# Kernel tuning notes

Measured on AMD Instinct MI355X. Metric: run time of the kernel, lower is better.

## Reference

```python
import math
import jax
import jax.numpy as jnp
from jax import lax
import numpy as np

D_MODEL = 1024
BATCH = 2
SEQ = 16384
DEPTH = 2

GRID_W = 64
CTX_LEN = 256
QBLK = 128
EPS = 1e-6
NEG_INF = -1e30
ROPE_DIM = 64
ROPE_BASE = 10000.0
N_MOD = 9
FFN_DIM = 2816
FFN_RES = 0.5
N_BRANCH = 3

DIFF_D = 64
DIFF_HEADS = D_MODEL // (2 * DIFF_D)
DIFF_V = 2 * DIFF_D
WIN_HEAD_DIM = 64
WIN_Q_HEADS = D_MODEL // WIN_HEAD_DIM
WIN_KV_HEADS = WIN_Q_HEADS // 4
WIN_GROUP = WIN_Q_HEADS // WIN_KV_HEADS
WINDOW = 128
WIN_SCALE = WIN_HEAD_DIM ** -0.5
MLA_HEADS = D_MODEL // 128
MLA_Q_RANK = 384
MLA_KV_RANK = 256
MLA_NOPE = 128
MLA_ROPE = ROPE_DIM
MLA_V = 128
MLA_SCALE = (MLA_NOPE + MLA_ROPE) ** -0.5

MIX_SPLITS = (
    DIFF_HEADS * 2 * DIFF_D,
    DIFF_HEADS * 2 * DIFF_D,
    DIFF_HEADS * DIFF_V,
    WIN_Q_HEADS * WIN_HEAD_DIM,
    WIN_KV_HEADS * WIN_HEAD_DIM,
    WIN_KV_HEADS * WIN_HEAD_DIM,
    MLA_Q_RANK,
    MLA_KV_RANK,
    MLA_ROPE,
    N_BRANCH * D_MODEL,
)
MIX_IN = sum(MIX_SPLITS)
MIX_CUTS = tuple(int(v) for v in np.cumsum(MIX_SPLITS)[:-1])


def rms_norm(x, g):
    xf = x.astype(jnp.float32)
    y = xf * lax.rsqrt(jnp.mean(xf * xf, axis=-1, keepdims=True) + EPS)
    return (y * g.astype(jnp.float32)).astype(x.dtype)


def modulate(x, shift, scale):
    return x * (1 + scale) + shift


def swiglu(x, w_in, w_out):
    a, b = jnp.split(x @ w_in, 2, axis=-1)
    return (jax.nn.silu(a) * b) @ w_out


def ffn_sublayer(t, shift, scale, gate, g_pre, g_post, w_in, w_out):
    y = swiglu(modulate(rms_norm(t, g_pre), shift, scale), w_in, w_out)
    return t + FFN_RES * gate * rms_norm(y, g_post)


def axial_rope_tables(n):
    rows = n // GRID_W
    row = jnp.repeat(jnp.arange(rows), GRID_W).astype(jnp.float32)
    col = jnp.tile(jnp.arange(GRID_W), rows).astype(jnp.float32)
    quarter = ROPE_DIM // 4
    inv_freq = 1.0 / (ROPE_BASE ** (jnp.arange(quarter, dtype=jnp.float32) / quarter))
    ang_r = row[:, None] * inv_freq
    ang_c = col[:, None] * inv_freq
    return (jnp.cos(ang_r), jnp.sin(ang_r), jnp.cos(ang_c), jnp.sin(ang_c))


def apply_rope2d(x, tabs):
    cr, sr, cc, sc = (t.reshape((1, t.shape[0]) + (1,) * (x.ndim - 3) + (t.shape[1],)) for t in tabs)
    xf = x.astype(jnp.float32)
    r1, r2, c1, c2 = jnp.split(xf, 4, axis=-1)
    out = jnp.concatenate([r1 * cr - r2 * sr, r2 * cr + r1 * sr,
                           c1 * cc - c2 * sc, c2 * cc + c1 * sc], axis=-1)
    return out.astype(x.dtype)


def maybe_rope(t, tabs):
    return t if tabs is None else apply_rope2d(t, tabs)


def project(hm, w_in):
    return jnp.split(hm @ w_in, MIX_CUTS, axis=-1)


def mixer_kv(parts, kv_norm_g, w_ukv, tabs):
    B, N = parts[0].shape[:2]
    a_k = maybe_rope(parts[1].reshape(B, N, DIFF_HEADS, 2, DIFF_D), tabs)
    a_v = parts[2].reshape(B, N, DIFF_HEADS, DIFF_V)
    b_k = maybe_rope(parts[4].reshape(B, N, WIN_KV_HEADS, WIN_HEAD_DIM), tabs)
    b_v = parts[5].reshape(B, N, WIN_KV_HEADS, WIN_HEAD_DIM)
    kv = (rms_norm(parts[7], kv_norm_g) @ w_ukv).reshape(B, N, MLA_HEADS, MLA_NOPE + MLA_V)
    c_kr = maybe_rope(parts[8], tabs)
    return (a_k, a_v, b_k, b_v, kv[..., :MLA_NOPE], c_kr, kv[..., MLA_NOPE:])


def mixer_q(parts, q_norm_g, w_uq, tabs):
    B, N = parts[0].shape[:2]
    a_q = maybe_rope(parts[0].reshape(B, N, DIFF_HEADS, 2, DIFF_D), tabs)
    b_q = maybe_rope(parts[3].reshape(B, N, WIN_KV_HEADS, WIN_GROUP, WIN_HEAD_DIM), tabs)
    q = (rms_norm(parts[6], q_norm_g) @ w_uq).reshape(B, N, MLA_HEADS, MLA_NOPE + MLA_ROPE)
    return (a_q, b_q, q[..., :MLA_NOPE], maybe_rope(q[..., MLA_NOPE:], tabs))


def diff_attend(q, k, v, lam):
    s = jnp.einsum('bqhnd,bkhnd->bhnqk', q, k, preferred_element_type=jnp.float32) / math.sqrt(DIFF_D)
    p = jax.nn.softmax(s, axis=-1)
    a = p[:, :, 0] - lam * p[:, :, 1]
    return jnp.einsum('bhqk,bkhe->bqhe', a.astype(v.dtype), v)


def sink_attend(q, segments, sink):
    B, Q = q.shape[:2]
    scores = []
    for k, v, mask in segments:
        s = jnp.einsum('bqhgd,bkhd->bhgqk', q, k, preferred_element_type=jnp.float32) * WIN_SCALE
        scores.append(s if mask is None else jnp.where(mask, s, NEG_INF))
    sink_col = jnp.broadcast_to(sink.astype(jnp.float32).reshape(1, WIN_KV_HEADS, WIN_GROUP, 1, 1),
                                (B, WIN_KV_HEADS, WIN_GROUP, Q, 1))
    p = jax.nn.softmax(jnp.concatenate(scores + [sink_col], axis=-1), axis=-1)
    outs = []
    start = 0
    for k, v, _ in segments:
        n = k.shape[1]
        outs.append(jnp.einsum('bhgqk,bkhd->bqhgd', p[..., start:start + n].astype(v.dtype), v))
        start += n
    return sum(outs[1:], outs[0])


def mla_attend(q_nope, q_rope, k_nope, k_rope, v):
    s = (jnp.einsum('bqhd,bkhd->bhqk', q_nope, k_nope, preferred_element_type=jnp.float32)
         + jnp.einsum('bqhr,bkr->bhqk', q_rope, k_rope, preferred_element_type=jnp.float32)) * MLA_SCALE
    p = jax.nn.softmax(s, axis=-1)
    return jnp.einsum('bhqk,bkhd->bqhd', p.astype(v.dtype), v)


def sweep_query_blocks(attend, qs, extra=()):
    S = qs[0].shape[1]
    nblk = S // QBLK
    blocks = tuple(jnp.moveaxis(q.reshape((q.shape[0], nblk, QBLK) + q.shape[2:]), 1, 0) for q in qs)
    out = lax.map(lambda xs: attend(*xs), blocks + tuple(extra))
    out = jnp.moveaxis(out, 0, 1)
    return out.reshape((out.shape[0], S) + out.shape[3:])


def band_blocks(t):
    B, S = t.shape[:2]
    nblk = S // QBLK
    tp = jnp.pad(t, [(0, 0), (QBLK, QBLK)] + [(0, 0)] * (t.ndim - 2))
    tp = tp.reshape((B, nblk + 2, QBLK) + t.shape[2:])
    band = jnp.concatenate([tp[:, :-2], tp[:, 1:-1], tp[:, 2:]], axis=2)
    return jnp.moveaxis(band, 1, 0)


def mix_latent(q, kv_lat, kv_ctx, lam, sink, band_mask, key_valid):
    a_q, b_q, c_qn, c_qr = q
    a_k, a_v, b_k, b_v, c_kn, c_kr, c_v = kv_lat
    ca_k, ca_v, cb_k, cb_v, cc_kn, cc_kr, cc_v = kv_ctx
    cat = lambda u, w: jnp.concatenate([u, w], axis=1)
    ka, va = cat(a_k, ca_k), cat(a_v, ca_v)
    ya = sweep_query_blocks(lambda qb: diff_attend(qb, ka, va, lam), (a_q,))
    yb = sweep_query_blocks(
        lambda qb, kb, vb, kvd: sink_attend(qb, ((kb, vb, band_mask & kvd[None, :]), (cb_k, cb_v, None)), sink),
        (b_q,), (band_blocks(b_k), band_blocks(b_v), key_valid))
    kn, kr, vc = cat(c_kn, cc_kn), cat(c_kr, cc_kr), cat(c_v, cc_v)
    yc = sweep_query_blocks(lambda qn, qr: mla_attend(qn, qr, kn, kr, vc), (c_qn, c_qr))
    return ya, yb, yc


def mix_context(q, kv_ctx, lam, sink):
    a_q, b_q, c_qn, c_qr = q
    a_k, a_v, b_k, b_v, c_kn, c_kr, c_v = kv_ctx
    ya = diff_attend(a_q, a_k, a_v, lam)
    yb = sink_attend(b_q, ((b_k, b_v, None),), sink)
    yc = mla_attend(c_qn, c_qr, c_kn, c_kr, c_v)
    return ya, yb, yc


def merge_branches(ya, yb, yc, gates, subln_g, lambda_init, branch_w, w_out):
    B, N = ya.shape[:2]
    ya = (rms_norm(ya, subln_g) * (1.0 - lambda_init)).reshape(B, N, DIFF_HEADS * DIFF_V)
    yb = yb.reshape(B, N, WIN_Q_HEADS * WIN_HEAD_DIM)
    yc = yc.reshape(B, N, MLA_HEADS * MLA_V)
    ga, gb, gc = jnp.split(jax.nn.sigmoid(gates), N_BRANCH, axis=-1)
    merged = ga * (ya @ branch_w[0]) + gb * (yb @ branch_w[1]) + gc * (yc @ branch_w[2])
    return merged @ w_out


def setup_inputs(seed: int = 0) -> dict:
    key = jax.random.key(seed)
    ks = jax.random.split(key, 19)
    nrm = lambda k, shape, scale: scale * jax.random.normal(k, shape, jnp.float32)
    return {
        'x': nrm(ks[0], (BATCH, SEQ, D_MODEL), 1.0),
        'c': nrm(ks[1], (BATCH, D_MODEL), 1.0),
        'ctx': nrm(ks[2], (BATCH, CTX_LEN, D_MODEL), 1.0),
        'c_ctx': nrm(ks[3], (D_MODEL,), 1.0),
        'ada_w': nrm(ks[4], (DEPTH, D_MODEL, N_MOD * D_MODEL), 0.3 * D_MODEL ** -0.5),
        'ada_b': nrm(ks[5], (DEPTH, N_MOD * D_MODEL), 0.02),
        'norm_g': 1.0 + nrm(ks[6], (DEPTH, 6, D_MODEL), 0.02),
        'ffn_w_in': nrm(ks[7], (DEPTH, 2, D_MODEL, 2 * FFN_DIM), D_MODEL ** -0.5),
        'ffn_w_out': nrm(ks[8], (DEPTH, 2, FFN_DIM, D_MODEL), FFN_DIM ** -0.5),
        'mix_w_in': nrm(ks[9], (DEPTH, D_MODEL, MIX_IN), D_MODEL ** -0.5),
        'diff_lambda': nrm(ks[10], (DEPTH, 4, DIFF_D), 0.1),
        'diff_subln_g': 1.0 + nrm(ks[11], (DEPTH, DIFF_V), 0.02),
        'win_sink': nrm(ks[12], (DEPTH, WIN_Q_HEADS), 0.5),
        'mla_q_norm_g': 1.0 + nrm(ks[13], (DEPTH, MLA_Q_RANK), 0.02),
        'mla_kv_norm_g': 1.0 + nrm(ks[14], (DEPTH, MLA_KV_RANK), 0.02),
        'mla_w_uq': nrm(ks[15], (DEPTH, MLA_Q_RANK, MLA_HEADS * (MLA_NOPE + MLA_ROPE)), MLA_Q_RANK ** -0.5),
        'mla_w_ukv': nrm(ks[16], (DEPTH, MLA_KV_RANK, MLA_HEADS * (MLA_NOPE + MLA_V)), MLA_KV_RANK ** -0.5),
        'branch_w': nrm(ks[17], (DEPTH, N_BRANCH, D_MODEL, D_MODEL), D_MODEL ** -0.5),
        'mix_w_out': nrm(ks[18], (DEPTH, D_MODEL, D_MODEL), D_MODEL ** -0.5),
    }


def reference(x, c, ctx, c_ctx, ada_w, ada_b, norm_g, ffn_w_in, ffn_w_out, mix_w_in,
              diff_lambda, diff_subln_g, win_sink, mla_q_norm_g, mla_kv_norm_g,
              mla_w_uq, mla_w_ukv, branch_w, mix_w_out):
    B, S, _ = x.shape
    tabs = axial_rope_tables(S)
    nblk = S // QBLK
    qq = jnp.arange(QBLK)[:, None]
    kk = jnp.arange(3 * QBLK)[None, :]
    band_mask = jnp.abs(kk - QBLK - qq) <= WINDOW
    kpos = jnp.arange(nblk)[:, None] * QBLK - QBLK + kk
    key_valid = (kpos >= 0) & (kpos < S)
    silu_c = jax.nn.silu(c)[:, None, :]
    silu_cc = jax.nn.silu(c_ctx)
    h = ctx
    for l in range(DEPTH):
        last = l == DEPTH - 1
        lambda_init = 0.8 - 0.6 * math.exp(-0.3 * l)
        mx = jnp.split(silu_c @ ada_w[l] + ada_b[l], N_MOD, axis=-1)
        mc = jnp.split(silu_cc @ ada_w[l] + ada_b[l], N_MOD, axis=-1)
        g = norm_g[l]
        dl = diff_lambda[l].astype(jnp.float32)
# ... rest of the reference not shown
```

## Files before the change

kernel.hip:

```cpp
#include <hip/hip_runtime.h>
#include <hip/hip_cooperative_groups.h>
#include <cstdio>
#include <cstdint>
#include <cmath>
namespace cg = cooperative_groups;

typedef unsigned short u16;
using bf16x8 = __attribute__((ext_vector_type(8))) short;
using f32x16 = __attribute__((ext_vector_type(16))) float;
using u32x4 = __attribute__((ext_vector_type(4))) unsigned;
using u32x2 = __attribute__((ext_vector_type(2))) unsigned;
using f32x4 = __attribute__((ext_vector_type(4))) float;
#define GAS __attribute__((address_space(1)))
#define GP(T, p) (reinterpret_cast<GAS T*>(reinterpret_cast<uintptr_t>(p)))
#define GPC(T, p) (reinterpret_cast<const GAS T*>(reinterpret_cast<uintptr_t>(p)))
typedef __bf16 bf2_t __attribute__((ext_vector_type(2)));
typedef float f2_t __attribute__((ext_vector_type(2)));
#define DI __device__ __forceinline__
#define MFMA(a, b, c) __builtin_amdgcn_mfma_f32_32x32x16_bf16((a), (b), (c), 0, 0, 0)

constexpr int DM = 1024, NB = 2, SEQ = 16384, CTX = 256, DEPTH = 2;
constexpr int MB = SEQ + CTX;
constexpr int MT = NB * MB;
constexpr int FFN = 2816;
constexpr int MIXIN = 8384, NPROJ = 5312;
constexpr float EPS = 1e-6f;
constexpr float LOG2E = 1.4426950408889634f;

constexpr size_t SZ_WIN = (size_t)2 * FFN * DM * 2;
constexpr size_t SZ_WOUT = (size_t)DM * FFN * 2;
constexpr size_t O_WIN = 0;
constexpr size_t O_WOUT = O_WIN + 2 * SZ_WIN;
constexpr size_t O_WMIX = O_WOUT + 2 * SZ_WOUT;
constexpr size_t O_WUQ = O_WMIX + (size_t)MIXIN * DM * 2;
constexpr size_t O_WUKV = O_WUQ + (size_t)1536 * 384 * 2;
constexpr size_t O_WBR = O_WUKV + (size_t)2048 * 256 * 2;
constexpr size_t O_WMO = O_WBR + (size_t)3 * DM * DM * 2;
constexpr size_t O_MODS = O_WMO + (size_t)DM * DM * 2;
constexpr size_t O_ROPE = O_MODS + (size_t)DEPTH * 3 * 9216 * 4;
constexpr size_t O_LAM = O_ROPE + 2 * 256 * 16 * 4;
constexpr size_t O_BAR = O_LAM + 256;
constexpr size_t O_TCTX = O_BAR + 16384;
constexpr size_t O_U = O_TCTX + (size_t)NB * CTX * DM * 4;
constexpr size_t O_RX = O_U + (size_t)MT * DM * 2;
constexpr size_t O_ACT = O_RX;
constexpr size_t O_Y = O_ACT + (size_t)MT * FFN * 2;
constexpr size_t END_FFN = O_Y + (size_t)MT * DM * 4;
constexpr size_t SZ1 = (size_t)MB * DM * 2;
constexpr size_t SZQ = (size_t)MB * 256 * 2;
constexpr size_t O_QA = O_RX;
constexpr size_t O_KA = O_QA + SZ1;
constexpr size_t O_VAT = O_KA + SZ1;
constexpr size_t O_QB = O_VAT + SZ1;
constexpr size_t O_KB = O_QB + SZ1;
constexpr size_t O_VBT = O_KB + SZQ;
constexpr size_t O_CQ = O_VBT + SZQ;
constexpr size_t O_CKV = O_CQ + (size_t)MB * 384 * 2;
constexpr size_t O_KR = O_CKV + SZQ;
constexpr size_t O_QC = O_KR + (size_t)MB * 64 * 2;
constexpr size_t O_KCN = O_QC + (size_t)MB * 1536 * 2;
constexpr size_t O_VCT = O_KCN + SZ1;
constexpr size_t O_YA = O_VCT + SZ1;
constexpr size_t END_MIX = O_YA + 3 * SZ1;
constexpr size_t O_SG = O_QA;
constexpr size_t O_MERGED = O_QB;
constexpr size_t O_YO = O_KCN;
constexpr size_t WS_NEED = END_MIX > END_FFN ? END_MIX : END_FFN;

struct Params {
  const float* in[19];
  float* out;
  char* ws;
  float inv_freq[16];
  float linit[2];
  int pad[2];
};

DI int otid() { int t = threadIdx.x; asm volatile("" : "+v"(t)); return t; }
DI char* ows(const Params& P) {
  const unsigned long long w = reinterpret_cast<unsigned long long>(P.ws);
  unsigned lo = __builtin_amdgcn_readfirstlane((unsigned)w), hi = __builtin_amdgcn_readfirstlane((unsigned)(w >> 32));
  asm volatile("" : "+s"(lo), "+s"(hi));
  return reinterpret_cast<char*>(((unsigned long long)hi << 32) | lo);
}
DI const char* uptr(const void* p) {
  const unsigned long long w = reinterpret_cast<unsigned long long>(p);
  const unsigned lo = __builtin_amdgcn_readfirstlane((unsigned)w), hi = __builtin_amdgcn_readfirstlane((unsigned)(w >> 32));
  return reinterpret_cast<const char*>(((unsigned long long)hi << 32) | lo);
}
DI int crow(int i, int h) { return (i & 3) + 8 * (i >> 2) + 4 * h; }
DI unsigned pk2(float a, float b) { f2_t v = {a, b}; bf2_t r = __builtin_convertvector(v, bf2_t); return __builtin_bit_cast(unsigned, r); }
DI float bflo(unsigned x) { return __uint_as_float(x << 16); }
DI float bfhi(unsigned x) { return __uint_as_float(x & 0xffff0000u); }
DI float wave_sum(float v) {
#pragma unroll
  for (int o = 32; o > 0; o >>= 1) v += __shfl_xor(v, o);
  return v;
}
DI float xhalf_max(float v) {
  auto rr = __builtin_amdgcn_permlane32_swap(__float_as_uint(v), __float_as_uint(v), false, false);
  return fmaxf(__uint_as_float(rr[0]), __uint_as_float(rr[1]));
}
DI float xhalf_sum(float v) {
  auto rr = __builtin_amdgcn_permlane32_swap(__float_as_uint(v), __float_as_uint(v), false, false);
  return __uint_as_float(rr[0]) + __uint_as_float(rr[1]);
}
DI float vmax3(float a, float b, float c) { float r; asm("v_max3_f32 %0, %1, %2, %3" : "=v"(r) : "v"(a), "v"(b), "v"(c)); return r; }
DI float sigmoidf_(float x) { return __builtin_amdgcn_rcpf(1.f + __builtin_amdgcn_exp2f(-LOG2E * x)); }
DI void st_bf16_tile(const f32x16& c, u16* dst, int h) {
#pragma unroll
  for (int q = 0; q < 4; ++q) {
    u32x2 v; v.x = pk2(c[4 * q], c[4 * q + 1]); v.y = pk2(c[4 * q + 2], c[4 * q + 3]);
    *GP(u32x2, dst + 8 * q + 4 * h) = v;
  }
}
DI void st_bf16_tile_vt(const f32x16& c, u16* dst, int h) {
#pragma unroll
  for (int q = 0; q < 4; ++q) {
    u32x2 v; v.x = pk2(c[4 * q], c[4 * q + 1]); v.y = pk2(c[4 * q + 2], c[4 * q + 3]);
    *GP(u32x2, dst + 16 * (q >> 1) + 8 * h + 4 * (q & 1)) = v;
  }
}
DI void st_f32_tile(const f32x16& c, float* dst, int h) {
#pragma unroll
  for (int q = 0; q < 4; ++q) {
    f32x4 v = {c[4 * q], c[4 * q + 1], c[4 * q + 2], c[4 * q + 3]};
    *GP(f32x4, dst + 8 * q + 4 * h) = v;
  }
}
DI void rope_tile(f32x16& c, const float* __restrict__ rope, int idx, int h) {
  const float* cp = rope + idx * 16 + 4 * h;
  const float* sp = cp + 256 * 16;
  const f32x4 c0 = *GPC(f32x4, cp), c1 = *GPC(f32x4, cp + 8);
  const f32x4 s0 = *GPC(f32x4, sp), s1 = *GPC(f32x4, sp + 8);
#define ROPE1(i, CS, SN) { const float x1 = c[i], x2 = c[(i) + 8]; c[i] = x1 * (CS) - x2 * (SN); c[(i) + 8] = x2 * (CS) + x1 * (SN); }
  ROPE1(0, c0.x, s0.x) ROPE1(1, c0.y, s0.y) ROPE1(2, c0.z, s0.z) ROPE1(3, c0.w, s0.w)
  ROPE1(4, c1.x, s1.x) ROPE1(5, c1.y, s1.y) ROPE1(6, c1.z, s1.z) ROPE1(7, c1.w, s1.w)
#undef ROPE1
}

template <bool TRANS>
DI void gemm_kloop(const u16* __restrict__ A, int lda, const u16* __restrict__ W, int ldw, int K, f32x16 (&acc)[2][2], char* lds) {
  const int tid = otid(), lane = tid & 63, wid = tid >> 6, r = lane & 31, h = lane >> 5;
  const int wm = wid >> 1, wn = wid & 1;
  const int lrow = tid >> 3, lkc = tid & 7;
  const unsigned voa = (unsigned)(lrow * lda + lkc * 8) * 2u, vob = (unsigned)(lrow * ldw + lkc * 8) * 2u;
  const char* Ab = reinterpret_cast<const char*>(A);
  const char* Wb = reinterpret_cast<const char*>(W);
  const int soff0 = lrow * 128 + ((lkc ^ ((lrow >> 1) & 7)) << 4);
  u32x4 ra0, ra1, ra2, ra3, rb0, rb1, rb2, rb3, rc0, rc1, rc2, rc3, rd0, rd1, rd2, rd3;
#define GLOAD(A0, A1, A2, A3, B0, B1, B2, B3, k0)                                \
  {                                                                              \
    const char* pa_ = Ab + (long)(k0) * 2;                                       \
    const char* pw_ = Wb + (long)(k0) * 2;                                       \
    A0 = *GPC(u32x4, pa_ + voa);                                                 \
    A1 = *GPC(u32x4, pa_ + (long)64 * lda + voa);                                \
    A2 = *GPC(u32x4, pa_ + (long)128 * lda + voa);                               \
    A3 = *GPC(u32x4, pa_ + (long)192 * lda + voa);                               \
    B0 = *GPC(u32x4, pw_ + vob);                                                 \
    B1 = *GPC(u32x4, pw_ + (long)64 * ldw + vob);                                \
    B2 = *GPC(u32x4, pw_ + (long)128 * ldw + vob);                               \
    B3 = *GPC(u32x4, pw_ + (long)192 * ldw + vob);                               \
  }
#define SSTORE(A0, A1, A2, A3, B0, B1, B2, B3, bufi)                             \
  {                                                                              \
    char* sb = lds + (bufi) * 32768 + soff0;                                     \
    *reinterpret_cast<u32x4*>(sb) = A0;                                          \
    *reinterpret_cast<u32x4*>(sb + 4096) = A1;                                   \
    *reinterpret_cast<u32x4*>(sb + 8192) = A2;                                   \
    *reinterpret_cast<u32x4*>(sb + 12288) = A3;                                  \
    *reinterpret_cast<u32x4*>(sb + 16384) = B0;                                  \
    *reinterpret_cast<u32x4*>(sb + 16384 + 4096) = B1;                           \
    *reinterpret_cast<u32x4*>(sb + 16384 + 8192) = B2;                           \
    *reinterpret_cast<u32x4*>(sb + 16384 + 12288) = B3;                          \
  }
#define SET0 ra0, ra1, ra2, ra3, rb0, rb1, rb2, rb3
#define SET1 rc0, rc1, rc2, rc3, rd0, rd1, rd2, rd3
#define GL(...) GLOAD(__VA_ARGS__)
#define SS(...) SSTORE(__VA_ARGS__)
  const int KT = K >> 6;
  const int xr = (r >> 1) & 7;
  const int aoff = (wm * 64 + r) * 128, boff = 16384 + (wn * 64 + r) * 128;
#define COMPUTE(bufi)                                                                                                              \
  {                                                                                                                                \
    const char* buf = lds + (bufi) * 32768;                                                                                        \
    bf16x8 a0n, a1n, b0n, b1n;                                                                                                     \
    {                                                                                                                              \
      const int co = (h ^ xr) << 4;                                                                                                \
      a0n = *reinterpret_cast<const bf16x8*>(buf + aoff + co); a1n = *reinterpret_cast<const bf16x8*>(buf + aoff + 4096 + co);     \
      b0n = *reinterpret_cast<const bf16x8*>(buf + boff + co); b1n = *reinterpret_cast<const bf16x8*>(buf + boff + 4096 + co);     \
    }                                                                                                                              \
    _Pragma("unroll") for (int s = 0; s < 4; ++s) {                                                                                \
      const bf16x8 a0 = a0n, a1 = a1n, b0 = b0n, b1 = b1n;                                                                         \
      if (s < 3) {                                                                                                                 \
        const int co = ((2 * (s + 1) + h) ^ xr) << 4;                                                                              \
        a0n = *reinterpret_cast<const bf16x8*>(buf + aoff + co); a1n = *reinterpret_cast<const bf16x8*>(buf + aoff + 4096 + co);   \
        b0n = *reinterpret_cast<const bf16x8*>(buf + boff + co); b1n = *reinterpret_cast<const bf16x8*>(buf + boff + 4096 + co);   \
      }                                                                                                                            \
      if (TRANS) {                                                                                                                 \
        acc[0][0] = MFMA(a0, b0, acc[0][0]); acc[0][1] = MFMA(a0, b1, acc[0][1]);                                                  \
        acc[1][0] = MFMA(a1, b0, acc[1][0]); acc[1][1] = MFMA(a1, b1, acc[1][1]);                                                  \
      } else {                                                                                                                     \
        acc[0][0] = MFMA(b0, a0, acc[0][0]); acc[0][1] = MFMA(b1, a0, acc[0][1]);                                                  \
        acc[1][0] = MFMA(b0, a1, acc[1][0]); acc[1][1] = MFMA(b1, a1, acc[1][1]);                                                  \
      }                                                                                                                            \
      __builtin_amdgcn_sched_barrier(0);                                                                                           \
    }                                                                                                                              \
  }
  GL(SET0, 0);
  SS(SET0, 0);
  GL(SET1, 64);
  __syncthreads();
  for (int kt = 0; kt < KT; kt += 2) {
    const bool m2 = kt + 2 < KT;
    if (m2) { GL(SET0, (kt + 2) * 64); }
    COMPUTE(0);
    SS(SET1, 1);
    __syncthreads();
    if (m2) { GL(SET1, (kt + 3) * 64); }
    COMPUTE(1);
    if (m2) { SS(SET0, 0); }
    __syncthreads();
  }
#undef GLOAD
#undef SSTORE
#undef SET0
#undef SET1
#undef GL
#undef SS
#undef COMPUTE
}

enum { EPI_SWIGLU = 0, EPI_YF32 = 1, EPI_PROJ = 2, EPI_UQKV = 3, EPI_SG = 4, EPI_MERGE = 5 };
struct GemmDesc {
  int epi, mtiles, ntiles, K, lda, skipctx;
  const u16* A; const u16* W;
  void* dst;
};

template <bool MERGE>
DI void gemm_phase(const GemmDesc& d, const Params& P, char* lds) {
  const int tid = otid(), lane = tid & 63, wid = tid >> 6, r = lane & 31, h = lane >> 5;
  const int wm = wid >> 1, wn = wid & 1;
  char* ws = ows(P);
  const float* rope = reinterpret_cast<const float*>(ws + O_ROPE);
  const int ntl = d.mtiles * d.ntiles;
  for (int t = blockIdx.x; t < ntl; t += gridDim.x) {
    int mt = t / d.ntiles;
    int nt = t - mt * d.ntiles;
    if (d.ntiles == 8) {
      const int m4 = d.mtiles & ~3;
      if (t < 8 * m4) {
        const int x = t & 7, k = t >> 3;
        nt = 4 * (x & 1) + (k & 3);
        mt = 4 * (k >> 2) + (x >> 1);
      }
    }
    if (d.skipctx && mt >= 128) mt += 2;
    const u16* A = d.A; const u16* W = d.W; int lda = d.lda, K = d.K;
    bool trans = false;
// ... 145 lines not shown
      const float* told_ = (lat_ ? d.told_lat : d.told_ctx) + toff_;                                             \
      _Pragma("unroll") for (int j = 0; j < 4; ++j) tn[j] = *GPC(f32x4, told_ + lane * 4 + 256 * j);             \
      if (has_y) {                                                                                               \
        const float* y_ = d.ybuf + (long)((g_) - d.yrow0) * DM;                                                  \
        _Pragma("unroll") for (int j = 0; j < 4; ++j) yn[j] = *GPC(f32x4, y_ + lane * 4 + 256 * j);              \
      }                                                                                                          \
    }                                                                                                            \
  }
  int gnext = d.g0 + blockIdx.x * 4 + wid;
  if (gnext < d.g1) { LOADROW(gnext) }
  while (gnext < d.g1) {
    const int g = gnext;
    const bool v = vn;
    f32x4 t[4], yv[4];
#pragma unroll
    for (int j = 0; j < 4; ++j) { t[j] = tn[j]; yv[j] = yn[j]; }
    gnext += stride;
    if (gnext < d.g1) { LOADROW(gnext) }
    if (!v) continue;
    const int b = g / MB, i = g - b * MB;
    const bool lat = i < SEQ;
    const int midx = lat ? b : 2;
    const long toff = lat ? ((long)(b * SEQ + i)) * DM : ((long)(b * CTX + i - SEQ)) * DM;
    if (has_y) {
      float ss = 0.f;
#pragma unroll
      for (int j = 0; j < 4; ++j) ss += yv[j].x * yv[j].x + yv[j].y * yv[j].y + yv[j].z * yv[j].z + yv[j].w * yv[j].w;
      ss = wave_sum(ss);
      const float rr = rsqrtf(ss * (1.f / DM) + EPS) * d.gscale;
      const float* gate = mods + (d.layer * 3 + midx) * 9216 + d.gate_idx * DM;
      const float* gp = normg + (d.layer * 6 + d.gpost_idx) * DM;
      float* tnew = (lat ? P.out : tctx) + toff;
#pragma unroll
      for (int j = 0; j < 4; ++j) {
        f32x4 ga = *GPC(f32x4, gate + lane * 4 + 256 * j);
        f32x4 gg = *GPC(f32x4, gp + lane * 4 + 256 * j);
        t[j].x += ga.x * (yv[j].x * rr * gg.x); t[j].y += ga.y * (yv[j].y * rr * gg.y);
        t[j].z += ga.z * (yv[j].z * rr * gg.z); t[j].w += ga.w * (yv[j].w * rr * gg.w);
        *GP(f32x4, tnew + lane * 4 + 256 * j) = t[j];
      }
    }
    if (d.has_u) {
      float ss = 0.f;
#pragma unroll
      for (int j = 0; j < 4; ++j) ss += t[j].x * t[j].x + t[j].y * t[j].y + t[j].z * t[j].z + t[j].w * t[j].w;
      ss = wave_sum(ss);
      const float rr = rsqrtf(ss * (1.f / DM) + EPS);
      const float* mu = mods + (d.ulayer * 3 + midx) * 9216;
      const float* sh = mu + d.shift_idx * DM; const float* sc = mu + d.scale_idx * DM;
      const float* gp = normg + (d.ulayer * 6 + d.gpre_idx) * DM;
      u16* u = U + (long)g * DM;
#pragma unroll
      for (int j = 0; j < 4; ++j) {
        f32x4 gg = *GPC(f32x4, gp + lane * 4 + 256 * j);
        f32x4 s1 = *GPC(f32x4, sc + lane * 4 + 256 * j);
        f32x4 s0 = *GPC(f32x4, sh + lane * 4 + 256 * j);
        float a = (t[j].x * rr * gg.x) * (1.f + s1.x) + s0.x, bb = (t[j].y * rr * gg.y) * (1.f + s1.y) + s0.y;
        float c = (t[j].z * rr * gg.z) * (1.f + s1.z) + s0.z, dd = (t[j].w * rr * gg.w) * (1.f + s1.w) + s0.w;
        u32x2 v2; v2.x = pk2(a, bb); v2.y = pk2(c, dd);
        *GP(u32x2, u + lane * 4 + 256 * j) = v2;
      }
    }
  }
#undef LOADROW
}

DI void r3_phase(int layer, const Params& P) {
  const int tid_ = otid(); const int lane = tid_ & 63, wid = tid_ >> 6;
  char* ws = ows(P);
  u16* cq = reinterpret_cast<u16*>(ws + O_CQ);
  u16* ckv = reinterpret_cast<u16*>(ws + O_CKV);
  const float* gq = P.in[13] + layer * 384;
  const float* gkv = P.in[14] + layer * 256;
  for (int row = blockIdx.x * 4 + wid; row < MB; row += gridDim.x * 4) {
    {
      u16* p = cq + (long)row * 384;
      float v[6]; float ss = 0.f;
#pragma unroll
      for (int j = 0; j < 3; ++j) {
        unsigned x = *GPC(unsigned, p + lane * 2 + 128 * j);
        v[2 * j] = bflo(x); v[2 * j + 1] = bfhi(x); ss += v[2 * j] * v[2 * j] + v[2 * j + 1] * v[2 * j + 1];
      }
      ss = wave_sum(ss);
      const float rr = rsqrtf(ss * (1.f / 384.f) + EPS);
#pragma unroll
      for (int j = 0; j < 3; ++j) {
        const int c = lane * 2 + 128 * j;
        *GP(unsigned, p + c) = pk2(v[2 * j] * rr * gq[c], v[2 * j + 1] * rr * gq[c + 1]);
      }
    }
    {
      u16* p = ckv + (long)row * 256;
      u32x2 x = *GPC(u32x2, p + lane * 4);
      float v0 = bflo(x.x), v1 = bfhi(x.x), v2 = bflo(x.y), v3 = bfhi(x.y);
      float ss = wave_sum(v0 * v0 + v1 * v1 + v2 * v2 + v3 * v3);
      const float rr = rsqrtf(ss * (1.f / 256.f) + EPS);
      const int c = lane * 4;
      u32x2 o; o.x = pk2(v0 * rr * gkv[c], v1 * rr * gkv[c + 1]); o.y = pk2(v2 * rr * gkv[c + 2], v3 * rr * gkv[c + 3]);
      *GP(u32x2, p + c) = o;
    }
  }
}

template <int DQK, int DV, int TYPE>
DI void attn_item(int layer, int qt, int head, char* lds, const Params& P) {
  const int tid = otid(), lane = tid & 63, wid = tid >> 6, r = lane & 31, h = lane >> 5;
  char* ws = ows(P);
  constexpr int NS = DQK / 16, NDV = DV / 32;
  constexpr bool DB = DQK == 64;
  constexpr int KBYTES = 64 * DQK * 2;
  constexpr int STAGE = DB ? 24576 : 0;
  constexpr int VOFF = DB ? 8192 : 24576;
  constexpr float SCALE = TYPE == 1 ? 0.07216878364870322f : 0.125f;
  constexpr float C = SCALE * LOG2E;
  const bool latent = qt < 128;
  int ta0, na, NT;
  if (!latent) { ta0 = 256; na = 4; NT = 4; }
  else if (TYPE == 2) { int lo = qt * 2 - 2; if (lo < 0) lo = 0; int hi = qt * 2 + 4; if (hi > 256) hi = 256; ta0 = lo; na = hi - lo; NT = na + 4; }
  else { ta0 = 0; na = 260; NT = 260; }
  const int qrow = qt * 128 + wid * 32 + r;
  const u16* Kp; int ldk; const u16* Vp;
  if (TYPE == 0) { Kp = reinterpret_cast<const u16*>(ws + O_KA) + head * 128; ldk = 1024; Vp = reinterpret_cast<const u16*>(ws + O_VAT) + (long)(head * 128) * MB; }
  else if (TYPE == 1) { Kp = reinterpret_cast<const u16*>(ws + O_KCN) + head * 128; ldk = 1024; Vp = reinterpret_cast<const u16*>(ws + O_VCT) + (long)(head * 128) * MB; }
  else { Kp = reinterpret_cast<const u16*>(ws + O_KB) + (head >> 2) * 64; ldk = 256; Vp = reinterpret_cast<const u16*>(ws + O_VBT) + (long)((head >> 2) * 64) * MB; }
  const u16* K2 = reinterpret_cast<const u16*>(ws + O_KR);
  const int kr_a = (DQK == 64) ? (tid >> 3) : (tid >> 4), kc_a = (DQK == 64) ? (tid & 7) : (tid & 15);
  const int kgo_a = kr_a * ldk + kc_a * 8;
  const int kso_a = kr_a * (DQK * 2) + ((kc_a ^ ((kr_a >> 1) & 7)) << 4);
  const int kr_b = tid >> 3, kc_b = 16 + (tid & 7);
  const int kgo_b = kr_b * 64 + (tid & 7) * 8;
  const int kso_b = kr_b * (DQK * 2) + ((kc_b ^ ((kr_b >> 1) & 7)) << 4);
  const int vdv = tid >> 3, vkc = tid & 7, vxs = (vdv >> 1) & 7;
  const unsigned vvo = (unsigned)(vdv * MB + vkc * 8) * 2u;
  const unsigned kvo_a = (unsigned)kgo_a * 2u, kvo_b = (unsigned)kgo_b * 2u;
  const int vso = VOFF + vdv * 128 + ((vkc ^ vxs) << 4);
  u32x4 kreg0, kreg1, kreg2, kreg3, kreg4, kreg5, vreg0, vreg1, vreg2, vreg3;
  const int xr = (r >> 1) & 7;
  constexpr int NMAPS = TYPE == 0 ? 2 : 1;
  u16* ya_dst = reinterpret_cast<u16*>(ws + O_YA) + (long)qrow * 1024 + head * 128;
  for (int map = 0; map < NMAPS; ++map) {
    const u16* Kb = Kp + map * 64;
    const u16* Qp;
    if (TYPE == 0) Qp = reinterpret_cast<const u16*>(ws + O_QA) + (long)qrow * 1024 + head * 128 + map * 64;
    else if (TYPE == 1) Qp = reinterpret_cast<const u16*>(ws + O_QC) + (long)qrow * 1536 + head * 192;
    else Qp = reinterpret_cast<const u16*>(ws + O_QB) + (long)qrow * 1024 + head * 64;
    constexpr int NQR = NS > 6 ? 6 : NS;
    bf16x8 qf[NQR];
#pragma unroll
    for (int s = 0; s < NQR; ++s) qf[s] = *GPC(bf16x8, Qp + 16 * s + 8 * h);
    char* qpark = lds + 40960 + tid * 16;
#pragma unroll
    for (int s = NQR; s < NS; ++s) *reinterpret_cast<bf16x8*>(qpark + (s - NQR) * 4096) = *GPC(bf16x8, Qp + 16 * s + 8 * h);
    float m_run, l_run;
    if (TYPE == 2) { m_run = P.in[12][layer * 16 + head] * (1.f / SCALE); l_run = h == 0 ? 1.f : 0.f; }
    else { m_run = -1e30f; l_run = 0.f; }
    f32x16 oacc[NDV];
#pragma unroll
    for (int d = 0; d < NDV; ++d)
#pragma unroll
      for (int i = 0; i < 16; ++i) oacc[d][i] = 0.f;
#define TILE_OF(j) ((j) < na ? ta0 + (j) : 256 + ((j) - na))
#define LDG(p) (*GPC(u32x4, p))
#define ATT_GLOAD(tile)                                                                                          \
  {                                                                                                              \
    const long key0 = (long)(tile) * 64;                                                                         \
    const char* kp_ = uptr(Kb + key0 * ldk);                                                    \
    if constexpr (DQK == 64) {                                                                                   \
      kreg0 = LDG(kp_ + kvo_a); kreg1 = LDG(kp_ + (long)64 * ldk + kvo_a);                                       \
    } else {                                                                                                     \
      kreg0 = LDG(kp_ + kvo_a); kreg1 = LDG(kp_ + (long)32 * ldk + kvo_a);                                       \
      kreg2 = LDG(kp_ + (long)64 * ldk + kvo_a); kreg3 = LDG(kp_ + (long)96 * ldk + kvo_a);                      \
      const char* k2_ = uptr(K2 + key0 * 64);                                           \
      kreg4 = LDG(k2_ + kvo_b); kreg5 = LDG(k2_ + 32 * 64 * 2 + kvo_b);                                          \
    }                                                                                                            \
    const char* vp_ = uptr(Vp + key0);                                                  \
    vreg0 = LDG(vp_ + vvo); vreg1 = LDG(vp_ + (long)64 * MB + vvo);                                              \
    if constexpr (DV == 128) { vreg2 = LDG(vp_ + (long)128 * MB + vvo); vreg3 = LDG(vp_ + (long)192 * MB + vvo); } \
  }
#define STV(sb, j, v) { *reinterpret_cast<u32x4*>((sb) + vso + (j) * 4096) = v; }
#define ATT_SSTORE(sb)                                                                                           \
  {                                                                                                              \
    if constexpr (DQK == 64) {                                                                                   \
      *reinterpret_cast<u32x4*>((sb) + kso_a) = kreg0; *reinterpret_cast<u32x4*>((sb) + kso_a + 4096) = kreg1;   \
    } else {                                                                                                     \
      *reinterpret_cast<u32x4*>((sb) + kso_a) = kreg0; *reinterpret_cast<u32x4*>((sb) + kso_a + 16 * 384) = kreg1; \
      *reinterpret_cast<u32x4*>((sb) + kso_a + 32 * 384) = kreg2; *reinterpret_cast<u32x4*>((sb) + kso_a + 48 * 384) = kreg3; \
      *reinterpret_cast<u32x4*>((sb) + kso_b) = kreg4; *reinterpret_cast<u32x4*>((sb) + kso_b + 32 * 384) = kreg5; \
    }                                                                                                            \
    STV(sb, 0, vreg0) STV(sb, 1, vreg1)                                                                          \
    if constexpr (DV == 128) { STV(sb, 2, vreg2) STV(sb, 3, vreg3) }                                             \
  }
    ATT_GLOAD(TILE_OF(0));
    ATT_SSTORE(lds);
    if constexpr (DB) { if (1 < NT) { ATT_GLOAD(TILE_OF(1)); } }
    __syncthreads();
    for (int j = 0; j < NT; ++j) {
      const int tile = TILE_OF(j);
      const char* sb = lds + (DB ? (j & 1) * STAGE : 0);
      if constexpr (DB) {
        char* sn = lds + ((j + 1) & 1) * STAGE;
        if (j + 1 < NT) { ATT_SSTORE(sn); }
        if (j + 2 < NT) { ATT_GLOAD(TILE_OF(j + 2)); }
      } else {
        if (j + 1 < NT) { ATT_GLOAD(TILE_OF(j + 1)); }
      }
      f32x16 s0, s1;
#pragma unroll
      for (int i = 0; i < 16; ++i) { s0[i] = 0.f; s1[i] = 0.f; }
      {
        bf16x8 kr0[3], kr1[3];
#define KFR(s_, slot_)                                                                          \
  {                                                                                             \
    const int co = ((2 * (s_) + h) ^ xr) << 4;                                                  \
    kr0[slot_] = *reinterpret_cast<const bf16x8*>(sb + r * (DQK * 2) + co);                     \
    kr1[slot_] = *reinterpret_cast<const bf16x8*>(sb + (32 + r) * (DQK * 2) + co);              \
  }
        KFR(0, 0) KFR(1, 1)
#pragma unroll
        for (int s = 0; s < NS; ++s) {
          if (s + 2 < NS) KFR(s + 2, (s + 2) % 3)
          bf16x8 qs;
          if constexpr (NS > NQR) { if (s < NQR) qs = qf[s < NQR ? s : 0]; else qs = *reinterpret_cast<const bf16x8*>(qpark + (s - NQR) * 4096); }
          else qs = qf[s];
          s0 = MFMA(kr0[s % 3], qs, s0);
          s1 = MFMA(kr1[s % 3], qs, s1);
          __builtin_amdgcn_sched_barrier(0);
        }
#undef KFR
      }
      if (TYPE == 2 && latent && j < na) {
        const int kb0 = tile * 64 - qrow;
#pragma unroll
        for (int i = 0; i < 16; ++i) {
          const int d0 = kb0 + crow(i, h), d1 = d0 + 32;
          if (d0 > 128 || d0 < -128) s0[i] = -1e30f;
          if (d1 > 128 || d1 < -128) s1[i] = -1e30f;
        }
      }
      asm volatile("s_nop 15" ::: "memory");
      __builtin_amdgcn_sched_barrier(0);
      const float tm0 = vmax3(s0[0], s0[1], s0[2]), tm1 = vmax3(s0[3], s0[4], s0[5]), tm2 = vmax3(s0[6], s0[7], s0[8]), tm3 = vmax3(s0[9], s0[10], s0[11]);
      const float tm4 = vmax3(s0[12], s0[13], s0[14]), tm5 = vmax3(s1[0], s1[1], s1[2]), tm6 = vmax3(s1[3], s1[4], s1[5]), tm7 = vmax3(s1[6], s1[7], s1[8]);
      const float tm8 = vmax3(s1[9], s1[10], s1[11]), tm9 = vmax3(s1[12], s1[13], s1[14]), tma = vmax3(s0[15], s1[15], tm0), tmb = vmax3(tm1, tm2, tm3);
      const float tmc = vmax3(tm4, tm5, tm6), tmd = vmax3(tm7, tm8, tm9);
      float tmax = xhalf_max(vmax3(vmax3(tma, tmb, tmc), tmd, tmd));
      const float mnew = fmaxf(m_run, tmax);
      const float alpha = __builtin_amdgcn_exp2f((m_run - mnew) * C);
      m_run = mnew;
      const float mc = -mnew * C;
      float pa = 0.f, pb = 0.f, pc = 0.f, pd = 0.f;
#pragma unroll
      for (int i = 0; i < 16; i += 2) {
        s0[i] = __builtin_amdgcn_exp2f(fmaf(s0[i], C, mc)); pa += s0[i];
        s0[i + 1] = __builtin_amdgcn_exp2f(fmaf(s0[i + 1], C, mc)); pb += s0[i + 1];
      }
#pragma unroll
      for (int i = 0; i < 16; i += 2) {
        s1[i] = __builtin_amdgcn_exp2f(fmaf(s1[i], C, mc)); pc += s1[i];
        s1[i + 1] = __builtin_amdgcn_exp2f(fmaf(s1[i + 1], C, mc)); pd += s1[i + 1];
      }
      l_run = l_run * alpha + ((pa + pb) + (pc + pd));
      if (__any(alpha != 1.f)) {
#pragma unroll
        for (int d = 0; d < NDV; ++d)
#pragma unroll
          for (int i = 0; i < 16; ++i) oacc[d][i] *= alpha;
      }
      bf16x8 pf[4];
#pragma unroll
      for (int sp = 0; sp < 2; ++sp) {
        u32x4 w0, w1;
        w0.x = pk2(s0[8 * sp + 0], s0[8 * sp + 1]); w0.y = pk2(s0[8 * sp + 2], s0[8 * sp + 3]);
        w0.z = pk2(s0[8 * sp + 4], s0[8 * sp + 5]); w0.w = pk2(s0[8 * sp + 6], s0[8 * sp + 7]);
        w1.x = pk2(s1[8 * sp + 0], s1[8 * sp + 1]); w1.y = pk2(s1[8 * sp + 2], s1[8 * sp + 3]);
        w1.z = pk2(s1[8 * sp + 4], s1[8 * sp + 5]); w1.w = pk2(s1[8 * sp + 6], s1[8 * sp + 7]);
        pf[sp] = __builtin_bit_cast(bf16x8, w0);
        pf[2 + sp] = __builtin_bit_cast(bf16x8, w1);
      }
      {
        const char* vb0 = sb + VOFF + r * 128;
#define VFRAG(d, B) (*reinterpret_cast<const bf16x8*>(vb0 + (d) * 4096 + (((2 * (B) + h) ^ xr) << 4)))
        bf16x8 vr[4];
        vr[0] = VFRAG(0, 0); vr[1] = VFRAG(0, 1); vr[2] = VFRAG(0, 2);
#pragma unroll
        for (int f = 0; f < NDV * 4; ++f) {
          if (f + 3 < NDV * 4) vr[(f + 3) & 3] = VFRAG((f + 3) >> 2, (f + 3) & 3);
          oacc[f >> 2] = MFMA(vr[f & 3], pf[f & 3], oacc[f >> 2]);
          __builtin_amdgcn_sched_barrier(0);
        }
#undef VFRAG
      }
      __syncthreads();
      if constexpr (!DB) {
        if (j + 1 < NT) { ATT_SSTORE(lds); }
        __syncthreads();
      }
    }
#undef ATT_GLOAD
#undef ATT_SSTORE
#undef STV
#undef LDG
#undef TILE_OF
    const float il = __builtin_amdgcn_rcpf(xhalf_sum(l_run));
    if (TYPE == 0 && map == 0) {
#pragma unroll
      for (int d = 0; d < NDV; ++d) {
        f32x16 o;
#pragma unroll
        for (int i = 0; i < 16; ++i) o[i] = oacc[d][i] * il;
        st_bf16_tile(o, ya_dst + d * 32, h);
      }
    } else if (TYPE == 0) {
      const float lam = reinterpret_cast<const float*>(ws + O_LAM)[layer];
      float ss = 0.f;
#pragma unroll
      for (int d = 0; d < NDV; ++d) {
#pragma unroll
        for (int q = 0; q < 4; ++q) {
          const u32x2 w = *GPC(u32x2, ya_dst + d * 32 + 8 * q + 4 * h);
          const float v0 = bflo(w.x) - lam * (oacc[d][4 * q + 0] * il), v1 = bfhi(w.x) - lam * (oacc[d][4 * q + 1] * il);
          const float v2 = bflo(w.y) - lam * (oacc[d][4 * q + 2] * il), v3 = bfhi(w.y) - lam * (oacc[d][4 * q + 3] * il);
          oacc[d][4 * q + 0] = v0; oacc[d][4 * q + 1] = v1; oacc[d][4 * q + 2] = v2; oacc[d][4 * q + 3] = v3;
          ss += v0 * v0 + v1 * v1 + v2 * v2 + v3 * v3;
        }
      }
      ss = xhalf_sum(ss);
      const float rr = rsqrtf(ss * (1.f / 128.f) + EPS) * (1.f - P.linit[layer]);
      const float* sg = P.in[11] + layer * 128;
#pragma unroll
      for (int d = 0; d < NDV; ++d) {
        f32x16 o;
#pragma unroll
        for (int q = 0; q < 4; ++q) {
          const f32x4 g4 = *GPC(f32x4, sg + d * 32 + 8 * q + 4 * h);
          o[4 * q] = oacc[d][4 * q] * rr * g4.x; o[4 * q + 1] = oacc[d][4 * q + 1] * rr * g4.y;
          o[4 * q + 2] = oacc[d][4 * q + 2] * rr * g4.z; o[4 * q + 3] = oacc[d][4 * q + 3] * rr * g4.w;
        }
        st_bf16_tile(o, ya_dst + d * 32, h);
      }
    } else {
      u16* dst = TYPE == 1 ? reinterpret_cast<u16*>(ws + O_YA + 2 * SZ1) + (long)qrow * 1024 + head * 128
                           : reinterpret_cast<u16*>(ws + O_YA + SZ1) + (long)qrow * 1024 + head * 64;
#pragma unroll
      for (int d = 0; d < NDV; ++d) {
        f32x16 o;
#pragma unroll
        for (int i = 0; i < 16; ++i) o[i] = oacc[d][i] * il;
        st_bf16_tile(o, dst + d * 32, h);
      }
    }
  }
  __syncthreads();
}

DI void attn_phase(int layer, const Params& P, char* lds) {
  const int NITEMS = layer + 1 < DEPTH ? 4096 + 64 : 4096;
  for (int w = blockIdx.x; w < NITEMS; w += gridDim.x) {
    if (w < 1024) attn_item<64, 128, 0>(layer, w >> 3, w & 7, lds, P);
    else if (w < 2048) attn_item<192, 128, 1>(layer, (w - 1024) >> 3, w & 7, lds, P);
    else if (w < 4096) attn_item<64, 64, 2>(layer, (w - 2048) >> 4, w & 15, lds, P);
    else if (w < 4112) attn_item<64, 128, 0>(layer, 128 + ((w - 4096) >> 3), w & 7, lds, P);
    else if (w < 4128) attn_item<192, 128, 1>(layer, 128 + ((w - 4112) >> 3), w & 7, lds, P);
    else attn_item<64, 64, 2>(layer, 128 + ((w - 4128) >> 4), w & 15, lds, P);
  }
}

DI void conv_tile(const float* __restrict__ src, int K, int N, u16* __restrict__ dst, int tile, int perm, char* lds) {
  float* sm = reinterpret_cast<float*>(lds);
  const int tid = otid();
  const int nts = N >> 6;
  const int kt = tile / nts, ntile = tile - kt * nts;
  const int k0 = kt * 64, n0 = ntile * 64;
#pragma unroll
  for (int j = 0; j < 16; ++j) {
    const int k = j * 4 + (tid >> 6), n = tid & 63;
    sm[k * 65 + n] = src[(long)(k0 + k) * N + n0 + n];
  }
  __syncthreads();
#pragma unroll
  for (int j = 0; j < 2; ++j) {
    const int n = (tid >> 3) + 32 * j, kc = tid & 7;
    float v[8];
#pragma unroll
    for (int e = 0; e < 8; ++e) v[e] = sm[(kc * 8 + e) * 65 + n];
    int nn = n0 + n;
    if (perm) { const int s = nn >= FFN ? 1 : 0; const int jj = nn - s * FFN; nn = 64 * (jj >> 5) + 32 * s + (jj & 31); }
    u32x4 o; o.x = pk2(v[0], v[1]); o.y = pk2(v[2], v[3]); o.z = pk2(v[4], v[5]); o.w = pk2(v[6], v[7]);
    *GP(u32x4, dst + (long)nn * K + k0 + kc * 8) = o;
  }
  __syncthreads();
}

constexpr int CONV_TILES = 7616;
DI void conv_phase(int layer, const Params& P, char* lds, int extra_first) {
  char* ws = ows(P);
  for (int t = blockIdx.x + extra_first; t < CONV_TILES + extra_first; t += gridDim.x) {
    int x = t - extra_first;
    const float* src; int K, N, perm = 0; u16* dst;
    if (x < 2816) { const int s = x / 1408; x -= s * 1408; src = P.in[7] + ((long)(layer * 2 + s)) * DM * 2 * FFN; K = DM; N = 2 * FFN; perm = 1; dst = reinterpret_cast<u16*>(ws + O_WIN + s * SZ_WIN); }
    else if (x < 4224) { x -= 2816; const int s = x / 704; x -= s * 704; src = P.in[8] + ((long)(layer * 2 + s)) * FFN * DM; K = FFN; N = DM; dst = reinterpret_cast<u16*>(ws + O_WOUT + s * SZ_WOUT); }
    else if (x < 6320) { x -= 4224; src = P.in[9] + (long)layer * DM * MIXIN; K = DM; N = MIXIN; dst = reinterpret_cast<u16*>(ws + O_WMIX); }
    else if (x < 6464) { x -= 6320; src = P.in[15] + (long)layer * 384 * 1536; K = 384; N = 1536; dst = reinterpret_cast<u16*>(ws + O_WUQ); }
    else if (x < 6592) { x -= 6464; src = P.in[16] + (long)layer * 256 * 2048; K = 256; N = 2048; dst = reinterpret_cast<u16*>(ws + O_WUKV); }
    else if (x < 7360) { x -= 6592; const int br = x / 256; x -= br * 256; src = P.in[17] + ((long)(layer * 3 + br)) * DM * DM; K = DM; N = DM; dst = reinterpret_cast<u16*>(ws + O_WBR) + (long)br * DM * DM; }
    else { x -= 7360; src = P.in[18] + (long)layer * DM * DM; K = DM; N = DM; dst = reinterpret_cast<u16*>(ws + O_WMO); }
    conv_tile(src, K, N, dst, x, perm, lds);
  }
}

DI void mods_item(int item, const Params& P, char* lds) {
  float* sv = reinterpret_cast<float*>(lds);
  float* red = sv + 3 * 1024;
  const int tid = otid();
  const int l = item / 144, nb = item - l * 144;
  for (int e = tid; e < 3 * 1024; e += 256) {
    const int v = e >> 10, k = e & 1023;
    const float x = v < 2 ? P.in[1][v * DM + k] : P.in[3][k];
    sv[e] = x / (1.f + __expf(-x));
  }
  __syncthreads();
  const int c = tid & 63, kg = tid >> 6;
  const float* w = P.in[4] + (long)l * DM * 9216 + nb * 64 + c;
  float a0 = 0.f, a1 = 0.f, a2 = 0.f;
  for (int k = kg * 256; k < kg * 256 + 256; ++k) {
    const float wv = w[(long)k * 9216];
    a0 += sv[k] * wv; a1 += sv[1024 + k] * wv; a2 += sv[2048 + k] * wv;
  }
  red[(kg * 3 + 0) * 64 + c] = a0; red[(kg * 3 + 1) * 64 + c] = a1; red[(kg * 3 + 2) * 64 + c] = a2;
  __syncthreads();
  if (tid < 192) {
    const int v = tid >> 6, cc = tid & 63;
    float s = red[(0 * 3 + v) * 64 + cc] + red[(1 * 3 + v) * 64 + cc] + red[(2 * 3 + v) * 64 + cc] + red[(3 * 3 + v) * 64 + cc];
    const int n = nb * 64 + cc;
    reinterpret_cast<float*>(ows(P) + O_MODS)[(l * 3 + v) * 9216 + n] = s + P.in[5][l * 9216 + n];
  }
  __syncthreads();
}

DI void misc_item(const Params& P) {
  const int tid = otid();
  float* rope = reinterpret_cast<float*>(ows(P) + O_ROPE);
  for (int e = tid; e < 256 * 16; e += 256) {
    const int p = e >> 4, j = e & 15;
    const float ang = (float)p * P.inv_freq[j];
    double a = (double)ang;
    const double TWO_PI = 6.283185307179586476925;
    a -= TWO_PI * rint(a / TWO_PI);
    const double q = a * 0.25, q2 = q * q;
    double sn = q * (1.0 + q2 * (-1.0 / 6 + q2 * (1.0 / 120 + q2 * (-1.0 / 5040 + q2 * (1.0 / 362880 + q2 * (-1.0 / 39916800 + q2 * (1.0 / 6227020800.0)))))));
    double cs = 1.0 + q2 * (-0.5 + q2 * (1.0 / 24 + q2 * (-1.0 / 720 + q2 * (1.0 / 40320 + q2 * (-1.0 / 3628800 + q2 * (1.0 / 479001600.0 + q2 * (-1.0 / 87178291200.0)))))));
    double s2 = 2 * sn * cs, c2 = cs * cs - sn * sn;
    double s4 = 2 * s2 * c2, c4 = c2 * c2 - s2 * s2;
    rope[e] = (float)c4;
    rope[256 * 16 + e] = (float)s4;
  }
  if (tid < DEPTH) {
// ... 178 lines not shown
```

Before: 23.11 ms.

## Reschedule attention inner loop: early K/V fragment loads and per-tile row-sum reduction

```diff
diff --git a/kernel.hip b/kernel.hip
--- a/kernel.hip
+++ b/kernel.hip
@@ -106,6 +106,8 @@
   return __uint_as_float(rr[0]) + __uint_as_float(rr[1]);
 }
 DI float vmax3(float a, float b, float c) { float r; asm("v_max3_f32 %0, %1, %2, %3" : "=v"(r) : "v"(a), "v"(b), "v"(c)); return r; }
+DI float vmax3w(float a, float b, float c, float dep) { float r; asm volatile("s_nop 15\n\tv_max3_f32 %0, %1, %2, %3" : "=v"(r) : "v"(a), "v"(b), "v"(c), "v"(dep)); return r; }
+DI float vmax3d(float a, float b, float c, float dep) { float r; asm("v_max3_f32 %0, %1, %2, %3" : "=v"(r) : "v"(a), "v"(b), "v"(c), "v"(dep)); return r; }
 DI float sigmoidf_(float x) { return __builtin_amdgcn_rcpf(1.f + __builtin_amdgcn_exp2f(-LOG2E * x)); }
 DI void st_bf16_tile(const f32x16& c, u16* dst, int h) {
 #pragma unroll
@@ -557,7 +559,7 @@
 #pragma unroll
     for (int s = NQR; s < NS; ++s) *reinterpret_cast<bf16x8*>(qpark + (s - NQR) * 4096) = *GPC(bf16x8, Qp + 16 * s + 8 * h);
     float m_run, l_run;
-    if (TYPE == 2) { m_run = P.in[12][layer * 16 + head] * (1.f / SCALE); l_run = h == 0 ? 1.f : 0.f; }
+    if (TYPE == 2) { m_run = P.in[12][layer * 16 + head] * (1.f / SCALE); l_run = 1.f; }
     else { m_run = -1e30f; l_run = 0.f; }
     f32x16 oacc[NDV];
 #pragma unroll
@@ -602,6 +604,17 @@
     for (int j = 0; j < NT; ++j) {
       const int tile = TILE_OF(j);
       const char* sb = lds + (DB ? (j & 1) * STAGE : 0);
+      constexpr int KD = 2, KRING = 3;
+      bf16x8 kr0[KRING], kr1[KRING];
+#define KFR(s_, slot_)                                                                          \
+  {                                                                                             \
+    const int co = ((2 * (s_) + h) ^ xr) << 4;                                                  \
+    kr0[slot_] = *reinterpret_cast<const bf16x8*>(sb + r * (DQK * 2) + co);                     \
+    kr1[slot_] = *reinterpret_cast<const bf16x8*>(sb + (32 + r) * (DQK * 2) + co);              \
+  }
+#pragma unroll
+      for (int s = 0; s < KD; ++s) KFR(s, s)
+      __builtin_amdgcn_sched_barrier(0);
       if constexpr (DB) {
         char* sn = lds + ((j + 1) & 1) * STAGE;
         if (j + 1 < NT) { ATT_SSTORE(sn); }
@@ -613,26 +626,24 @@
 #pragma unroll
       for (int i = 0; i < 16; ++i) { s0[i] = 0.f; s1[i] = 0.f; }
       {
-        bf16x8 kr0[3], kr1[3];
-#define KFR(s_, slot_)                                                                          \
-  {                                                                                             \
-    const int co = ((2 * (s_) + h) ^ xr) << 4;                                                  \
-    kr0[slot_] = *reinterpret_cast<const bf16x8*>(sb + r * (DQK * 2) + co);                     \
-    kr1[slot_] = *reinterpret_cast<const bf16x8*>(sb + (32 + r) * (DQK * 2) + co);              \
-  }
-        KFR(0, 0) KFR(1, 1)
 #pragma unroll
         for (int s = 0; s < NS; ++s) {
-          if (s + 2 < NS) KFR(s + 2, (s + 2) % 3)
+          if (s + KD < NS) KFR(s + KD, (s + KD) % KRING)
           bf16x8 qs;
           if constexpr (NS > NQR) { if (s < NQR) qs = qf[s < NQR ? s : 0]; else qs = *reinterpret_cast<const bf16x8*>(qpark + (s - NQR) * 4096); }
           else qs = qf[s];
-          s0 = MFMA(kr0[s % 3], qs, s0);
-          s1 = MFMA(kr1[s % 3], qs, s1);
+          s0 = MFMA(kr0[s % KRING], qs, s0);
+          s1 = MFMA(kr1[s % KRING], qs, s1);
           __builtin_amdgcn_sched_barrier(0);
         }
 #undef KFR
       }
+      const char* vb0 = sb + VOFF + r * 128;
+#define VFRAG(d, B) (*reinterpret_cast<const bf16x8*>(vb0 + (d) * 4096 + (((2 * (B) + h) ^ xr) << 4)))
+      constexpr int VD = 3;
+      bf16x8 vr[8];
+#pragma unroll
+      for (int g = 0; g < VD; ++g) vr[g] = VFRAG(g >> 2, g & 3);
       if (TYPE == 2 && latent && j < na) {
         const int kb0 = tile * 64 - qrow;
 #pragma unroll
@@ -642,11 +653,11 @@
           if (d1 > 128 || d1 < -128) s1[i] = -1e30f;
         }
       }
-      asm volatile("s_nop 15" ::: "memory");
-      __builtin_amdgcn_sched_barrier(0);
-      const float tm0 = vmax3(s0[0], s0[1], s0[2]), tm1 = vmax3(s0[3], s0[4], s0[5]), tm2 = vmax3(s0[6], s0[7], s0[8]), tm3 = vmax3(s0[9], s0[10], s0[11]);
-      const float tm4 = vmax3(s0[12], s0[13], s0[14]), tm5 = vmax3(s1[0], s1[1], s1[2]), tm6 = vmax3(s1[3], s1[4], s1[5]), tm7 = vmax3(s1[6], s1[7], s1[8]);
-      const float tm8 = vmax3(s1[9], s1[10], s1[11]), tm9 = vmax3(s1[12], s1[13], s1[14]), tma = vmax3(s0[15], s1[15], tm0), tmb = vmax3(tm1, tm2, tm3);
+      const float tm0 = vmax3w(s0[0], s0[1], s0[2], s1[0]);
+      const float tm1 = vmax3d(s0[3], s0[4], s0[5], tm0), tm2 = vmax3d(s0[6], s0[7], s0[8], tm1), tm3 = vmax3d(s0[9], s0[10], s0[11], tm2);
+      const float tm4 = vmax3d(s0[12], s0[13], s0[14], tm3);
+      const float tm5 = vmax3d(s1[0], s1[1], s1[2], tm4), tm6 = vmax3d(s1[3], s1[4], s1[5], tm5), tm7 = vmax3d(s1[6], s1[7], s1[8], tm5);
+      const float tm8 = vmax3d(s1[9], s1[10], s1[11], tm5), tm9 = vmax3d(s1[12], s1[13], s1[14], tm5), tma = vmax3d(s0[15], s1[15], tm0, tm5), tmb = vmax3(tm1, tm2, tm3);
       const float tmc = vmax3(tm4, tm5, tm6), tmd = vmax3(tm7, tm8, tm9);
       float tmax = xhalf_max(vmax3(vmax3(tma, tmb, tmc), tmd, tmd));
       const float mnew = fmaxf(m_run, tmax);
@@ -664,7 +675,8 @@
         s1[i] = __builtin_amdgcn_exp2f(fmaf(s1[i], C, mc)); pc += s1[i];
         s1[i + 1] = __builtin_amdgcn_exp2f(fmaf(s1[i + 1], C, mc)); pd += s1[i + 1];
       }
-      l_run = l_run * alpha + ((pa + pb) + (pc + pd));
+      const float ps = xhalf_sum((pa + pb) + (pc + pd));
+      l_run = l_run * alpha + ps;
       if (__any(alpha != 1.f)) {
 #pragma unroll
         for (int d = 0; d < NDV; ++d)
@@ -683,14 +695,10 @@
         pf[2 + sp] = __builtin_bit_cast(bf16x8, w1);
       }
       {
-        const char* vb0 = sb + VOFF + r * 128;
-#define VFRAG(d, B) (*reinterpret_cast<const bf16x8*>(vb0 + (d) * 4096 + (((2 * (B) + h) ^ xr) << 4)))
-        bf16x8 vr[4];
-        vr[0] = VFRAG(0, 0); vr[1] = VFRAG(0, 1); vr[2] = VFRAG(0, 2);
 #pragma unroll
         for (int f = 0; f < NDV * 4; ++f) {
-          if (f + 3 < NDV * 4) vr[(f + 3) & 3] = VFRAG((f + 3) >> 2, (f + 3) & 3);
-          oacc[f >> 2] = MFMA(vr[f & 3], pf[f & 3], oacc[f >> 2]);
+          if (f + VD < NDV * 4) vr[(f + VD) & 7] = VFRAG((f + VD) >> 2, (f + VD) & 3);
+          oacc[f >> 2] = MFMA(vr[f & 7], pf[f & 3], oacc[f >> 2]);
           __builtin_amdgcn_sched_barrier(0);
         }
 #undef VFRAG
@@ -706,7 +714,7 @@
 #undef STV
 #undef LDG
 #undef TILE_OF
-    const float il = __builtin_amdgcn_rcpf(xhalf_sum(l_run));
+    const float il = 1.f / l_run;
     if (TYPE == 0 && map == 0) {
 #pragma unroll
       for (int d = 0; d < NDV; ++d) {
```

After: 22.63 ms. 2.1% less time.
